# Performance work log

Hardware: AMD Instinct MI355X
Metric: run time of the kernel (lower is better)

Reference implementation:

```python
import math
import jax
import jax.numpy as jnp
from jax import lax

D_MODEL = 1024
BATCH = 4
SEQ = 8192
DEPTH = 2

GRID_W = 64
CTX_LEN = 256

RW_HEADS = 6
RW_HEAD_DIM = 64
RW_WIDTH = 384
RW_DECAY_LORA = 64
RW_AAA_LORA = 64
RW_GATE_LORA = 128
RW_GN_EPS = 64e-5

S5_GROUPS = 16
S5_GROUP_CH = 16
S5_WIDTH = 256
S5_STATE = 64
S5_DT_MIN = 1e-3
S5_DT_MAX = 1e-1

ML_HEADS = 4
ML_HEAD_DIM = 96
ML_WIDTH = 384
ML_CHUNK = 64
ML_EPS = 1e-5

D_FF = 2816
N_BRANCH = 3
N_MOD = 9
LN_EPS = 1e-5
DEEPNORM_ALPHA = (2.0 * DEPTH) ** 0.25
DEEPNORM_BETA = (8.0 * DEPTH) ** -0.25

CONV_COLS = 3 * RW_WIDTH + 2 * ML_WIDTH
IN_SPLITS = (CONV_COLS, ML_WIDTH, ML_WIDTH, 4 * ML_HEADS, S5_WIDTH, RW_DECAY_LORA, RW_AAA_LORA, RW_GATE_LORA, N_BRANCH * D_MODEL)
IN_WIDTH = CONV_COLS + 2 * ML_WIDTH + 4 * ML_HEADS + S5_WIDTH + RW_DECAY_LORA + RW_AAA_LORA + RW_GATE_LORA + N_BRANCH * D_MODEL


def _split(z, sizes):
    parts, start = [], 0
    for s in sizes:
        parts.append(z[..., start:start + s])
        start += s
    return parts


def _standardize(x, eps):
    xf = x.astype(jnp.float32)
    xc = xf - jnp.mean(xf, axis=-1, keepdims=True)
    return xc * lax.rsqrt(jnp.mean(xc * xc, axis=-1, keepdims=True) + eps)


def _post_norm(x, delta, g, b):
    y = _standardize(DEEPNORM_ALPHA * x + delta, LN_EPS) * g.astype(jnp.float32) + b.astype(jnp.float32)
    return y.astype(x.dtype)


def _modulation(cvec, w, b):
    m = jnp.dot(jax.nn.silu(cvec), w) + b
    return jnp.split(m[..., None, :], N_MOD, axis=-1)


def _swiglu(u, wg, wu, wd):
    return jnp.dot(jax.nn.silu(jnp.dot(u, wg)) * jnp.dot(u, wu), wd)


def _ffn_half(x, shift, scale, gate, wg, wu, wd, g, b):
    u = x * (1.0 + scale) + shift
    return _post_norm(x, 0.5 * gate * _swiglu(u, wg, wu, wd), g, b)


def _conv_grid(z, w):
    b, l, ch = z.shape
    rows = l // GRID_W
    y = lax.conv_general_dilated(z.reshape(b, rows, GRID_W, ch), w[:, :, None, :].astype(z.dtype),
                                 window_strides=(1, 1), padding='SAME',
                                 dimension_numbers=('NHWC', 'HWIO', 'NHWC'), feature_group_count=ch)
    return y.reshape(b, l, ch)


def _conv_seq(z, w):
    wr = w[1].astype(z.dtype)
    zp = jnp.pad(z, ((0, 0), (1, 1), (0, 0)))
    return zp[:, :-2] * wr[0] + zp[:, 1:-1] * wr[1] + zp[:, 2:] * wr[2]


def _rwkv7_scan(r, w, k, v, kk, a, s0, reverse):
    def step(s, inp):
        r_t, w_t, k_t, v_t, kk_t, a_t = inp
        sa = jnp.einsum('bhvk,bhk->bhv', s, kk_t)
        s = s * w_t[:, :, None, :] - sa[..., None] * (kk_t * a_t)[:, :, None, :] + v_t[..., None] * k_t[:, :, None, :]
        return s, jnp.einsum('bhvk,bhk->bhv', s, r_t)
    xs = tuple(jnp.moveaxis(t, 1, 0) for t in (r, w, k, v, kk, a))
    s_fin, ys = lax.scan(step, s0, xs, reverse=reverse)
    return jnp.moveaxis(ys, 0, 1), s_fin


def _rwkv7_branch(r, k, v, w_dn, a_dn, g_dn, p, init):
    b, l, _ = r.shape
    f32 = jnp.float32
    hd = lambda t: t.astype(f32).reshape(b, l, RW_HEADS, RW_HEAD_DIM)
    rh, vh = hd(r), hd(v)
    kk = hd(k * p['rw_k_k'])
    kk = kk * lax.rsqrt(jnp.maximum(jnp.sum(kk * kk, axis=-1, keepdims=True), 1e-24))
    g = jnp.dot(jax.nn.sigmoid(g_dn), p['rw_g_up'])
    r_k = p['rw_r_k'].astype(f32)
    y_sum, bonus, finals = None, None, []
    for d, rev in enumerate((False, True)):
        w_log = -jax.nn.softplus(-(p['rw_w0'][d] + jnp.dot(jnp.tanh(w_dn), p['rw_w_up'][d]))) - 0.5
        decay = jnp.exp(-jnp.exp(w_log.astype(f32)))
        a = jax.nn.sigmoid(p['rw_a0'][d] + jnp.dot(a_dn, p['rw_a_up'][d]))
        k_d = hd(k * (1.0 + (a - 1.0) * p['rw_k_a']))
        s0 = jnp.zeros((b, RW_HEADS, RW_HEAD_DIM, RW_HEAD_DIM), f32) if init is None else init[d]
        y_d, s_d = _rwkv7_scan(rh, hd(decay), k_d, vh, kk, hd(a), s0, rev)
        bonus_d = jnp.sum(rh * k_d * r_k, axis=-1, keepdims=True) * vh
        y_sum = y_d if y_sum is None else y_sum + y_d
        bonus = bonus_d if bonus is None else bonus + bonus_d
        finals.append(s_d)
    y = _standardize(y_sum, RW_GN_EPS).reshape(b, l, RW_WIDTH) * p['rw_gn_g'].astype(f32) + p['rw_gn_b'].astype(f32)
    y = (y + bonus.reshape(b, l, RW_WIDTH)) * g
    return y.astype(r.dtype), finals


def _diag_combine(e1, e2):
    a1, b1 = e1
    a2, b2 = e2
    return a1 * a2, a2 * b1 + b2


def _s5_direction(ug, a_re, a_im, log_dt, b_re, b_im, c_re, c_im, x0, reverse):
    f32 = jnp.float32
    lam = lax.complex(jnp.minimum(a_re.astype(f32), -1e-4), a_im.astype(f32))
    a_bar = jnp.exp(lam * jnp.exp(log_dt.astype(f32))[:, None])
    b_bar = ((a_bar - 1.0) / lam)[..., None] * lax.complex(b_re.astype(f32), b_im.astype(f32))
    bu = jnp.einsum('blgh,gnh->blgn', ug.astype(jnp.complex64), b_bar)
    if reverse:
        bu = bu[:, ::-1]
    if x0 is not None:
        bu = bu.at[:, 0].add(a_bar * x0)
    a_seq = jnp.broadcast_to(a_bar, (1,) + bu.shape[1:])
    _, xs = lax.associative_scan(_diag_combine, (a_seq, bu), axis=1)
    y = jnp.einsum('blgn,ghn->blgh', xs, lax.complex(c_re.astype(f32), c_im.astype(f32))).real
    if reverse:
        y = y[:, ::-1]
    return y, xs[:, -1]


def _s5_branch(u, p, init):
    b, l, _ = u.shape
    f32 = jnp.float32
    ug = u.astype(f32).reshape(b, l, S5_GROUPS, S5_GROUP_CH)
    y = ug * p['s5_d'].astype(f32).reshape(S5_GROUPS, S5_GROUP_CH)
    finals = []
    for d, rev in enumerate((False, True)):
        y_d, x_d = _s5_direction(ug, p['s5_a_re'][d], p['s5_a_im'][d], p['s5_log_dt'][d],
                                 p['s5_b_re'][d], p['s5_b_im'][d], p['s5_c_re'][d], p['s5_c_im'][d],
                                 None if init is None else init[d], rev)
        y = y + y_d
        finals.append(x_d)
    y = jax.nn.gelu(y.reshape(b, l, S5_WIDTH))
    y = y * jax.nn.sigmoid(jnp.dot(y, p['s5_glu_w'].astype(f32)) + p['s5_glu_b'].astype(f32))
    return y.astype(u.dtype), finals


def _mlstm_direction(q, k, v, ig, fg, state0, reverse):
    if reverse:
        q, k, v, ig, fg = (t[:, ::-1] for t in (q, k, v, ig, fg))
    b, l, h, dh = q.shape
    nc = l // ML_CHUNK

    def chunks(t):
        t = t.reshape((b, nc, ML_CHUNK) + t.shape[2:])
        return jnp.moveaxis(jnp.moveaxis(t, 1, 0), 3, 2)

    lower_tri = jnp.tril(jnp.ones((ML_CHUNK, ML_CHUNK), dtype=bool))

    def step(carry, inp):
        c_prev, n_prev, m_prev = carry
        qc, kc, vc, ic, fc = inp
        bcum = jnp.cumsum(fc, axis=-1)
        logd = jnp.where(lower_tri, bcum[..., :, None] - bcum[..., None, :] + ic[..., None, :], -jnp.inf)
        log_inter = bcum + m_prev[..., None]
        m = jnp.maximum(log_inter, jnp.max(logd, axis=-1))
        inter = jnp.exp(log_inter - m)
        s = jnp.einsum('bhjd,bhsd->bhjs', qc, kc) * jnp.exp(logd - m[..., None])
        num = inter[..., None] * jnp.einsum('bhvk,bhjk->bhjv', c_prev, qc) + jnp.einsum('bhjs,bhsv->bhjv', s, vc)
        den = inter * jnp.einsum('bhk,bhjk->bhj', n_prev, qc) + jnp.sum(s, axis=-1)
        hc = num / jnp.maximum(jnp.abs(den), jnp.exp(-m))[..., None]
        b_last = bcum[..., -1]
        log_w = b_last[..., None] - bcum + ic
        m_new = jnp.maximum(b_last + m_prev, jnp.max(log_w, axis=-1))
        wgt = jnp.exp(log_w - m_new[..., None])
        dec = jnp.exp(b_last + m_prev - m_new)
        c_new = dec[..., None, None] * c_prev + jnp.einsum('bhs,bhsv,bhsk->bhvk', wgt, vc, kc)
        n_new = dec[..., None] * n_prev + jnp.einsum('bhs,bhsk->bhk', wgt, kc)
        return (c_new, n_new, m_new), hc

    state, hs = lax.scan(step, state0, tuple(chunks(t) for t in (q, k, v, ig, fg)))
    hs = jnp.moveaxis(jnp.moveaxis(hs, 2, 3), 0, 1).reshape(b, l, h, dh)
    if reverse:
        hs = hs[:, ::-1]
    return hs, state


def _mlstm_branch(q, k, v, o, gl, p, init):
    b, l, _ = q.shape
    f32 = jnp.float32
    hd = lambda t: t.astype(f32).reshape(b, l, ML_HEADS, ML_HEAD_DIM)
    qh = hd(jax.nn.silu(q))
    kh = hd(jax.nn.silu(k)) * (ML_HEAD_DIM ** -0.5)
    vh = hd(v)
    gates = gl.astype(f32).reshape(b, l, 2, 2, ML_HEADS) + p['ml_gate_b'].astype(f32)
    h_sum, finals = None, []
    for d, rev in enumerate((False, True)):
        if init is None:
            s0 = (jnp.zeros((b, ML_HEADS, ML_HEAD_DIM, ML_HEAD_DIM), f32),
                  jnp.zeros((b, ML_HEADS, ML_HEAD_DIM), f32),
                  jnp.zeros((b, ML_HEADS), f32))
        else:
            s0 = init[d]
        h_d, s_d = _mlstm_direction(qh, kh, vh, gates[:, :, d, 0], jax.nn.log_sigmoid(gates[:, :, d, 1]), s0, rev)
# ... rest of the reference not shown
```

## Files before the change

kernel.hip:

```cpp
#include <hip/hip_runtime.h>
#include <hip/hip_cooperative_groups.h>
#include <cstdio>
namespace cg = cooperative_groups;

typedef unsigned short bf16_t;
typedef _Float16 hf;
typedef hf hf4 __attribute__((ext_vector_type(4)));
typedef hf hf8 __attribute__((ext_vector_type(8)));
typedef __attribute__((ext_vector_type(8))) short bf16x8;
typedef __attribute__((ext_vector_type(4))) float f32x4;
typedef unsigned int u32x4 __attribute__((ext_vector_type(4)));

#define M_LAT 32768
#define M_ALL 33792
#define NTHR 256
#define LDS_BYTES 73728
#define ALPHA 1.41421356237f

#define W_GU0 0
#define W_D0 5767168
#define W_GU1 8650752
#define W_D1 14417920
#define W_IN 17301504
#define W_WUP0 23740416
#define W_WUP1 23764992
#define W_AUP0 23789568
#define W_AUP1 23814144
#define W_GUP 23838720
#define W_GLU 23887872
#define W_UPRW 23953408
#define W_UPS5 24346624
#define W_UPML 24608768
#define W_OUT 25001984
#define W_TOTAL 26050560

struct P {
  const float* in[40];
  float* out; float* sctx; float* mod;
  bf16_t* U; bf16_t* Y; bf16_t* W; char* R; unsigned* bar;
};

__device__ __forceinline__ int get_tid() { int t = __builtin_amdgcn_workitem_id_x(); asm volatile("" : "+v"(t)); return t; }
__device__ __forceinline__ bf16_t f2bf(float f) { return __builtin_bit_cast(unsigned short, (_Float16)f); }
__device__ __forceinline__ float bf2f(bf16_t h) { return (float)__builtin_bit_cast(_Float16, h); }
__device__ __forceinline__ float sigmoidf_(float x) { return __builtin_amdgcn_rcpf(1.f + __expf(-x)); }
__device__ __forceinline__ float tanhf_(float x) { return 1.f - 2.f * __builtin_amdgcn_rcpf(1.f + __expf(2.f * x)); }
__device__ __forceinline__ float siluf_(float x) { return x * __builtin_amdgcn_rcpf(1.f + __expf(-x)); }
__device__ __forceinline__ float* srow(const P& p, int m) { return m < M_LAT ? p.out + (size_t)m * 1024 : p.sctx + (size_t)(m - M_LAT) * 1024; }
__device__ __forceinline__ const float* modp(const P& p, int l, int m, int k) { int mv = m < M_LAT ? (m >> 13) : 4; return p.mod + (size_t)(l * 5 + mv) * 9216 + k * 1024; }
template <int C> __device__ __forceinline__ float dppf(float x) { return __int_as_float(__builtin_amdgcn_update_dpp(0, __float_as_int(x), C, 0xf, 0xf, false)); }
__device__ __forceinline__ float rowsum16(float x) { x += dppf<0x128>(x); x += dppf<0x124>(x); x += dppf<0x122>(x); x += dppf<0x121>(x); return x; }
__device__ __forceinline__ float wavesum(float x) { for (int o = 32; o > 0; o >>= 1) x += __shfl_xor(x, o); return x; }

template <int NB>
__device__ __forceinline__ void gemm_main_t(const bf16_t* __restrict__ A, int lda, const bf16_t* __restrict__ B, int ldb, int K,
                                          f32x4 (&acc)[4][NB], char* lds) {
  const int tid = get_tid(), lane = tid & 63, wid = tid >> 6, wr = wid >> 1, wc = wid & 1;
  const int fr = lane & 15, fq = lane >> 4;
  const int sr = tid >> 3, skc = tid & 7;
  const bf16_t* ga = A + (size_t)sr * lda + skc * 8;
  const bf16_t* gb = B + (size_t)sr * ldb + skc * 8;
  u32x4 ra0[4], rb0[NB], ra1[4], rb1[NB];
  const int soff = sr * 144 + skc * 16;
  const int nk = K >> 6;
  const int aoff = (wr * 64 + fr) * 144 + fq * 16;
  const int boff = 18432 + (wc * (NB * 16) + fr) * 144 + fq * 16;
#define G_LOAD(RA, RB, kt) { _Pragma("unroll") for (int i = 0; i < 4; ++i) { RA[i] = *(const u32x4*)(ga + (size_t)(i * 32) * lda + (kt) * 64); if (i < NB) RB[i] = *(const u32x4*)(gb + (size_t)(i * 32) * ldb + (kt) * 64); } }
#define G_STORE(RA, RB, buf) { char* d_ = lds + (buf) * 36864 + soff; _Pragma("unroll") for (int i = 0; i < 4; ++i) { *(u32x4*)(d_ + i * 32 * 144) = RA[i]; if (i < NB) *(u32x4*)(d_ + 18432 + i * 32 * 144) = RB[i]; } }
#define G_COMP(buf) { const char* cur = lds + (buf) * 36864; _Pragma("unroll") for (int ks = 0; ks < 2; ++ks) { hf8 af[4], bfr[NB]; \
    _Pragma("unroll") for (int m = 0; m < 4; ++m) af[m] = *(const hf8*)(cur + aoff + m * 16 * 144 + ks * 64); \
    _Pragma("unroll") for (int n = 0; n < NB; ++n) bfr[n] = *(const hf8*)(cur + boff + n * 16 * 144 + ks * 64); \
    _Pragma("unroll") for (int m = 0; m < 4; ++m) _Pragma("unroll") for (int n = 0; n < NB; ++n) acc[m][n] = __builtin_amdgcn_mfma_f32_16x16x32_f16(af[m], bfr[n], acc[m][n], 0, 0, 0); } }
  G_LOAD(ra0, rb0, 0)
  { const int k1 = nk > 1 ? 1 : 0; G_LOAD(ra1, rb1, k1) }
  G_STORE(ra0, rb0, 0)
  __syncthreads();
  for (int kt = 0; kt < nk; kt += 2) {
    { const int k2 = kt + 2 < nk ? kt + 2 : nk - 1; G_LOAD(ra0, rb0, k2) }
    G_COMP(0)
    G_STORE(ra1, rb1, 1)
    __syncthreads();
    { const int k3 = kt + 3 < nk ? kt + 3 : nk - 1; G_LOAD(ra1, rb1, k3) }
    if (kt + 1 < nk) G_COMP(1)
    G_STORE(ra0, rb0, 0)
    __syncthreads();
  }
}
__device__ __forceinline__ void gemm_main(const bf16_t* __restrict__ A, int lda, const bf16_t* __restrict__ B, int ldb, int K, f32x4 (&acc)[4][4], char* lds) {
  gemm_main_t<4>(A, lda, B, ldb, K, acc, lds);
}
template <int KT>
__device__ __forceinline__ void gemm_small_t(const bf16_t* __restrict__ A, int lda, const bf16_t* __restrict__ B, int ldb, f32x4 (&acc)[4][4], char* lds) {
  const int tid = get_tid(), lane = tid & 63, wid = tid >> 6, wr = wid >> 1, wc = wid & 1;
  const int fr = lane & 15, fq = lane >> 4;
  const int sr = tid >> 3, skc = tid & 7;
  const bf16_t* ga = A + (size_t)sr * lda + skc * 8;
  const bf16_t* gb = B + (size_t)sr * ldb + skc * 8;
  const int soff = sr * 144 + skc * 16;
  const int aoff = (wr * 64 + fr) * 144 + fq * 16;
  const int boff = 18432 + (wc * 64 + fr) * 144 + fq * 16;
  u32x4 ra[KT][4], rb[KT][4];
#pragma unroll
  for (int kt = 0; kt < KT; ++kt)
#pragma unroll
    for (int i = 0; i < 4; ++i) { ra[kt][i] = *(const u32x4*)(ga + (size_t)(i * 32) * lda + kt * 64); rb[kt][i] = *(const u32x4*)(gb + (size_t)(i * 32) * ldb + kt * 64); }
#pragma unroll
  for (int kt = 0; kt < KT; ++kt)
#pragma unroll
    for (int i = 0; i < 4; ++i) { *(u32x4*)(lds + kt * 36864 + soff + i * 32 * 144) = ra[kt][i]; *(u32x4*)(lds + kt * 36864 + 18432 + soff + i * 32 * 144) = rb[kt][i]; }
  __syncthreads();
#pragma unroll
  for (int kt = 0; kt < KT; ++kt) {
    const char* cur = lds + kt * 36864;
#pragma unroll
    for (int ks = 0; ks < 2; ++ks) {
      hf8 af[4], bfr[4];
#pragma unroll
      for (int m = 0; m < 4; ++m) af[m] = *(const hf8*)(cur + aoff + m * 16 * 144 + ks * 64);
#pragma unroll
      for (int n = 0; n < 4; ++n) bfr[n] = *(const hf8*)(cur + boff + n * 16 * 144 + ks * 64);
#pragma unroll
      for (int m = 0; m < 4; ++m)
#pragma unroll
        for (int n = 0; n < 4; ++n) acc[m][n] = __builtin_amdgcn_mfma_f32_16x16x32_f16(bfr[n], af[m], acc[m][n], 0, 0, 0);
    }
  }
  __syncthreads();
}

template <int SM>
__device__ __forceinline__ bool tile_map_sm(int b, int nb, int it, int Mt, int Nt, int SN, int& tm, int& tn) {
  const int xcd = b & 7, li = b >> 3, nloc = nb >> 3;
  const int T = SM * SN; const int nsn = Nt / SN; const int nsuper = (Mt / SM) * nsn;
  const int o = li + it * nloc; const int k = o / T, w = o - k * T;
  const int s = xcd + 8 * k;
  if (s >= nsuper) return false;
  const int sm = s / nsn, sn = s - sm * nsn;
  tm = sm * SM + (w % SM); tn = sn * SN + (w / SM);
  return true;
}
__device__ __forceinline__ bool tile_map_v(int b, int nb, int it, int Mt, int Nt, int SN, int& tm, int& tn) {
  const int nsn = Nt / SN;
  if (nsn * (Mt >> 3) % 8 == 0 || nsn >= 8) return tile_map_sm<8>(b, nb, it, Mt, Nt, SN, tm, tn);
  return tile_map_sm<1>(b, nb, it, Mt, Nt, SN, tm, tn);
}
__device__ __forceinline__ bool tile_map(int it, int Mt, int Nt, int SN, int& tm, int& tn) { return tile_map_v(blockIdx.x, gridDim.x, it, Mt, Nt, SN, tm, tn); }
#define ZERO_ACC(a) _Pragma("unroll") for (int m_ = 0; m_ < 4; ++m_) _Pragma("unroll") for (int n_ = 0; n_ < 4; ++n_) a[m_][n_] = (f32x4){0.f, 0.f, 0.f, 0.f};
#define EPI_VARS const int tid = get_tid(), lane = tid & 63, wid = tid >> 6, wr = wid >> 1, wc = wid & 1, fr = lane & 15, fq = lane >> 4; (void)wr; (void)wc; (void)fr; (void)fq;
#define EPI_ROW_BEGIN(m0) _Pragma("unroll") for (int m = 0; m < 4; ++m) _Pragma("unroll") for (int j = 0; j < 4; ++j) { const int row = (m0) + wr * 64 + m * 16 + fq * 4 + j; (void)row;
#define EPI_COL_BEGIN(n0) _Pragma("unroll") for (int n = 0; n < 4; ++n) { const int col = (n0) + wc * 64 + n * 16 + fr; const float val = acc[m][n][j]; (void)col; (void)val;
#define EPI_COL_END }
#define EPI_ROW_END }
#define EPI_BEGIN(m0, n0) EPI_ROW_BEGIN(m0) EPI_COL_BEGIN(n0)
#define EPI_END } }

struct Job { const float* src; int K, N; int dst; int mode; };
__device__ __forceinline__ Job get_job(const P& p, int l, int j) {
  Job r; r.mode = 0;
  switch (j) {
    case 0: r.src = p.in[8] + (size_t)(l * 2 + 0) * 1024 * 2816; r.K = 1024; r.N = 2816; r.dst = W_GU0; r.mode = 1; break;
    case 1: r.src = p.in[9] + (size_t)(l * 2 + 0) * 1024 * 2816; r.K = 1024; r.N = 2816; r.dst = W_GU0; r.mode = 2; break;
    case 2: r.src = p.in[10] + (size_t)(l * 2 + 0) * 2816 * 1024; r.K = 2816; r.N = 1024; r.dst = W_D0; break;
    case 3: r.src = p.in[8] + (size_t)(l * 2 + 1) * 1024 * 2816; r.K = 1024; r.N = 2816; r.dst = W_GU1; r.mode = 1; break;
    case 4: r.src = p.in[9] + (size_t)(l * 2 + 1) * 1024 * 2816; r.K = 1024; r.N = 2816; r.dst = W_GU1; r.mode = 2; break;
    case 5: r.src = p.in[10] + (size_t)(l * 2 + 1) * 2816 * 1024; r.K = 2816; r.N = 1024; r.dst = W_D1; break;
    case 6: r.src = p.in[11] + (size_t)l * 1024 * 6288; r.K = 1024; r.N = 6288; r.dst = W_IN; break;
    case 7: r.src = p.in[14] + (size_t)(l * 2 + 0) * 64 * 384; r.K = 64; r.N = 384; r.dst = W_WUP0; break;
    case 8: r.src = p.in[14] + (size_t)(l * 2 + 1) * 64 * 384; r.K = 64; r.N = 384; r.dst = W_WUP1; break;
    case 9: r.src = p.in[16] + (size_t)(l * 2 + 0) * 64 * 384; r.K = 64; r.N = 384; r.dst = W_AUP0; break;
    case 10: r.src = p.in[16] + (size_t)(l * 2 + 1) * 64 * 384; r.K = 64; r.N = 384; r.dst = W_AUP1; break;
// ... 41 lines not shown
  const int tid = get_tid();
  int ntiles[NJOBS]; int total = 0;
#pragma unroll
  for (int j = 0; j < NJOBS; ++j) { Job jb = get_job(p, l, j); ntiles[j] = (jb.K >> 6) * ((jb.N + 63) >> 6); total += ntiles[j]; }
  const int nmod = with_mod ? 288 : 0;
  float* tile = (float*)lds;
  for (int t = blockIdx.x; t < total + nmod; t += gridDim.x) {
    if (t < nmod) { mod_task(p, t, lds); continue; }
    int tt = t - nmod; int j = 0;
#pragma unroll
    for (int q = 0; q < NJOBS; ++q) { if (j == q && tt >= ntiles[q]) { tt -= ntiles[q]; j = q + 1; } }
    Job jb = get_job(p, l, j);
    const int nkt = jb.K >> 6;
    const int k0 = (tt % nkt) * 64, n0 = (tt / nkt) * 64;
    {
      const int c = tid & 63, r0 = tid >> 6;
      const bool ok = (n0 + c) < jb.N;
#pragma unroll
      for (int i = 0; i < 16; ++i) { int r = r0 + i * 4; tile[r * 65 + c] = ok ? jb.src[(size_t)(k0 + r) * jb.N + n0 + c] : 0.f; }
    }
    __syncthreads();
    {
      const int nn = tid >> 2, q = tid & 3; const int n = n0 + nn;
      if (n < jb.N) {
        int drow = n;
        if (jb.mode == 1) drow = (n >> 5) * 64 + (n & 31);
        else if (jb.mode == 2) drow = (n >> 5) * 64 + 32 + (n & 31);
        bf16_t* d = p.W + jb.dst + (size_t)drow * jb.K + k0 + q * 16;
        unsigned pk[8];
#pragma unroll
        for (int i = 0; i < 8; ++i) { unsigned lo = f2bf(tile[(q * 16 + 2 * i) * 65 + nn]); unsigned hi = f2bf(tile[(q * 16 + 2 * i + 1) * 65 + nn]); pk[i] = lo | (hi << 16); }
        *(uint4*)d = make_uint4(pk[0], pk[1], pk[2], pk[3]);
        *(uint4*)(d + 8) = make_uint4(pk[4], pk[5], pk[6], pk[7]);
      }
    }
    __syncthreads();
  }
}

__device__ __forceinline__ void ph_rows(const P& p, int mode, int l, int ln_idx, int Mrows, bool writeU, int ul, int ks) {
  const int lane = get_tid() & 63, wid = get_tid() >> 6;
  const int nw = gridDim.x * 4;
  const float* g = p.in[6] + (size_t)(l * 3 + ln_idx) * 1024;
  const float* b = p.in[7] + (size_t)(l * 3 + ln_idx) * 1024;
  for (int m = blockIdx.x * 4 + wid; m < Mrows; m += nw) {
    float* s = srow(p, m);
    const float* src = s;
    if (mode == 0) src = m < M_LAT ? p.in[0] + (size_t)m * 1024 : p.in[2] + (size_t)(m - M_LAT) * 1024;
    float4 v[4];
#pragma unroll
    for (int i = 0; i < 4; ++i) v[i] = *(const float4*)(src + lane * 4 + i * 256);
    if (mode == 1) {
      float sum = 0;
#pragma unroll
      for (int i = 0; i < 4; ++i) sum += v[i].x + v[i].y + v[i].z + v[i].w;
      sum = wavesum(sum);
      const float mean = sum * (1.f / 1024.f);
      float sq = 0;
#pragma unroll
      for (int i = 0; i < 4; ++i) { v[i].x -= mean; v[i].y -= mean; v[i].z -= mean; v[i].w -= mean; sq += v[i].x * v[i].x + v[i].y * v[i].y + v[i].z * v[i].z + v[i].w * v[i].w; }
      sq = wavesum(sq);
      const float rstd = rsqrtf(sq * (1.f / 1024.f) + 1e-5f);
#pragma unroll
      for (int i = 0; i < 4; ++i) {
        float4 gg = *(const float4*)(g + lane * 4 + i * 256), bb = *(const float4*)(b + lane * 4 + i * 256);
        v[i].x = v[i].x * rstd * gg.x + bb.x; v[i].y = v[i].y * rstd * gg.y + bb.y; v[i].z = v[i].z * rstd * gg.z + bb.z; v[i].w = v[i].w * rstd * gg.w + bb.w;
      }
    }
#pragma unroll
    for (int i = 0; i < 4; ++i) *(float4*)(s + lane * 4 + i * 256) = v[i];
    if (writeU) {
      const float* sh = modp(p, ul, m, ks); const float* scl = modp(p, ul, m, ks + 1);
#pragma unroll
      for (int i = 0; i < 4; ++i) {
        float4 a = *(const float4*)(sh + lane * 4 + i * 256), c = *(const float4*)(scl + lane * 4 + i * 256);
        unsigned lo = f2bf(v[i].x * (1.f + c.x) + a.x) | ((unsigned)f2bf(v[i].y * (1.f + c.y) + a.y) << 16);
        unsigned hi = f2bf(v[i].z * (1.f + c.z) + a.z) | ((unsigned)f2bf(v[i].w * (1.f + c.w) + a.w) << 16);
        *(uint2*)(p.U + (size_t)m * 1024 + lane * 4 + i * 256) = make_uint2(lo, hi);
      }
    }
  }
}

__device__ __forceinline__ void ph_ffn_up(const P& p, int s, int Mt, char* lds) {
  EPI_VARS
  bf16_t* HM = (bf16_t*)p.R;
  const bf16_t* Wt = p.W + (s ? W_GU1 : W_GU0);
  const int ntile = Mt * 44;
  for (int it = 0;; ++it) {
    int tm, tn; if (!tile_map(it, Mt, 44, 4, tm, tn)) break; const int m0 = tm * 128, n0 = tn * 128;
    f32x4 acc[4][4]; ZERO_ACC(acc)
    gemm_main(p.U + (size_t)m0 * 1024, 1024, Wt + (size_t)n0 * 1024, 1024, 1024, acc, lds);
    const int hb = ((n0 + wc * 64) >> 6) * 32;
#pragma unroll
    for (int m = 0; m < 4; ++m)
#pragma unroll
      for (int n = 0; n < 2; ++n)
#pragma unroll
        for (int j = 0; j < 4; ++j) {
          const int row = m0 + wr * 64 + m * 16 + fq * 4 + j; const int hc = hb + n * 16 + fr;
          HM[(size_t)row * 2816 + hc] = f2bf(siluf_(acc[m][n][j]) * acc[m][n + 2][j]);
        }
  }
}
__device__ __forceinline__ void ph_ffn_down(const P& p, int l, int s, int Mt, char* lds) {
  EPI_VARS
  const bf16_t* HM = (const bf16_t*)p.R;
  const bf16_t* Wt = p.W + (s ? W_D1 : W_D0);
  const int gk = s ? 8 : 2;
  const int ntile = Mt * 8;
  for (int it = 0;; ++it) {
    int tm, tn; if (!tile_map(it, Mt, 8, 8, tm, tn)) break; const int m0 = tm * 128, n0 = tn * 128;
    f32x4 acc[4][4]; ZERO_ACC(acc)
    gemm_main(HM + (size_t)m0 * 2816, 2816, Wt + (size_t)n0 * 2816, 2816, 2816, acc, lds);
    EPI_ROW_BEGIN(m0)
      float* sp = srow(p, row) + n0 + wc * 64 + fr; const float* gp = modp(p, l, row, gk) + n0 + wc * 64 + fr;
#pragma unroll
      for (int n = 0; n < 4; ++n) sp[n * 16] = ALPHA * sp[n * 16] + 0.5f * gp[n * 16] * acc[m][n][j];
    EPI_ROW_END
  }
}

#define RW_ZRW(p) ((hf*)(p).R)
#define RW_RKV(p) (RW_ZRW(p) + (size_t)M_ALL * 1152)
#define RW_LA(p) ((bf16_t*)(RW_RKV(p) + (size_t)M_ALL * 1152))
#define RW_KK(p) ((hf*)(RW_LA(p) + (size_t)M_ALL * 256))
#define RW_KD(p) (RW_KK(p) + (size_t)M_ALL * 384)
#define RW_KA(p) (RW_KD(p) + (size_t)2 * M_ALL * 384)
#define RW_YR(p) (RW_KA(p) + (size_t)2 * M_ALL * 384)

#define S5_ZH(p) ((hf*)RW_LA(p))
#define S5_YG(p) ((p).W + W_GU0)
#define S5_E(p) ((float2*)((p).R + (size_t)M_ALL * 9728))
#define S5_X(p) S5_E(p)

#define ML_Z(p) ((hf*)(p).R)
#define ML_GL(p) ((float*)(ML_Z(p) + (size_t)M_ALL * 1536))
#define ML_QK(p) ((hf*)(ML_GL(p) + (size_t)M_ALL * 16))
#define ML_DC(p) ((float*)(ML_QK(p) + (size_t)M_ALL * 768))
#define ML_DN(p) (ML_DC(p) + (size_t)4224 * 9216)
#define ML_SC(p) (ML_DN(p) + (size_t)4224 * 96)
#define ML_MP(p) (ML_SC(p) + (size_t)4224 * 2)

__device__ __forceinline__ void ph_z_rw(const P& p, char* lds) {
  EPI_VARS
  hf* ZRW = RW_ZRW(p); bf16_t* LA = RW_LA(p);
  const int Mt = 264; const int ntile = Mt * 11;
  for (int it = 0;; ++it) {
    int tm, tn; if (!tile_map(it, Mt, 11, 11, tm, tn)) break; const int m0 = tm * 128;
    const int wrow = tn < 9 ? tn * 128 : 2960 + (tn - 9) * 128;
    f32x4 acc[4][4]; ZERO_ACC(acc)
    gemm_main(p.U + (size_t)m0 * 1024, 1024, p.W + W_IN + (size_t)wrow * 1024, 1024, 1024, acc, lds);
    if (tn < 9) {
      EPI_BEGIN(m0, tn * 128)
        ZRW[(size_t)row * 1152 + col] = (hf)val;
      EPI_END
    } else {
      EPI_BEGIN(m0, (tn - 9) * 128)
        float o = col < 64 ? tanhf_(val) : (col < 128 ? val : sigmoidf_(val));
        LA[(size_t)row * 256 + col] = f2bf(o);
      EPI_END
    }
  }
}
__device__ __forceinline__ void ph_z_s5(const P& p, char* lds, int vb, int nvb) {
  EPI_VARS
  hf* Z = S5_ZH(p);
  const int Mt = 264;
  for (int it = 0;; ++it) {
    int tm, tn; if (!tile_map_v(vb, nvb, it, Mt, 2, 2, tm, tn)) break; const int m0 = tm * 128;
    f32x4 acc[4][4]; ZERO_ACC(acc)
    gemm_main(p.U + (size_t)m0 * 1024, 1024, p.W + W_IN + (size_t)(2704 + tn * 128) * 1024, 1024, 1024, acc, lds);
    EPI_BEGIN(m0, tn * 128)
      Z[(size_t)row * 256 + col] = (hf)val;
    EPI_END
  }
}
__device__ __forceinline__ void ph_z_ml(const P& p, char* lds) {
  EPI_VARS
  hf* Z = ML_Z(p); float* GL = ML_GL(p);
  const int Mt = 264; const int ntile = Mt * 13;
  for (int it = 0;; ++it) {
    int tm, tn; if (!tile_map(it, Mt, 13, 13, tm, tn)) break; const int m0 = tm * 128;
    f32x4 acc[4][4]; ZERO_ACC(acc)
    gemm_main(p.U + (size_t)m0 * 1024, 1024, p.W + W_IN + (size_t)(1152 + tn * 128) * 1024, 1024, 1024, acc, lds);
    if (tn < 12) {
      EPI_BEGIN(m0, tn * 128)
        Z[(size_t)row * 1536 + col] = (hf)val;
      EPI_END
    } else {
      EPI_BEGIN(m0, 0)
        if (col < 16) GL[(size_t)row * 16 + col] = val;
      EPI_END
    }
  }
}

template <int which>
__device__ __forceinline__ void ph_conv(const P& p, int l) {
  constexpr int nch = which == 0 ? 144 : 96;
  constexpr int ldin = which == 0 ? 1152 : 1536;
  constexpr int cbase = which == 0 ? 0 : 1152;
  const hf* Zin = which == 0 ? RW_ZRW(p) : ML_Z(p);
  const float* cw = p.in[12] + (size_t)l * 9 * 1920;
  const unsigned total = (unsigned)(M_ALL / 4) * nch;
  for (unsigned idx = blockIdx.x * NTHR + get_tid(); idx < (total + 63u) / 64u * 64u; idx += gridDim.x * NTHR) {
    const bool act = idx < total;
    const int tg = act ? (int)(idx / (unsigned)nch) : 0; const int ch = act ? (int)(idx % (unsigned)nch) : 0; const int c0 = ch * 8;
    const int m0 = tg * 4;
    float o[4][8];
#pragma unroll
    for (int t = 0; t < 4; ++t)
#pragma unroll
      for (int i = 0; i < 8; ++i) o[t][i] = 0.f;
    const bool lat = m0 < M_LAT;
    const int bb = m0 >> 13, tt = lat ? (m0 & 8191) : ((m0 - M_LAT) & 255);
    const int gr = tt >> 6, gc0 = lat ? (tt & 63) : tt;
    const int ncol = lat ? 64 : 256;
#pragma unroll
    for (int dr = -1; dr <= 1; ++dr) {
      const int rr = gr + dr;
      const bool rowok = lat ? (rr >= 0 && rr < 128) : (dr == 0);
      if (!rowok) continue;
      const float* w = cw + ((dr + 1) * 3) * 1920 + cbase + c0;
      float wv[3][8];
#pragma unroll
      for (int k = 0; k < 3; ++k) { const float4 a = *(const float4*)(w + k * 1920), b = *(const float4*)(w + k * 1920 + 4);
        wv[k][0] = a.x; wv[k][1] = a.y; wv[k][2] = a.z; wv[k][3] = a.w; wv[k][4] = b.x; wv[k][5] = b.y; wv[k][6] = b.z; wv[k][7] = b.w; }
      const int mrow = lat ? ((bb << 13) + rr * 64) : (m0 - gc0);
#pragma unroll
      for (int cc = 0; cc < 6; ++cc) {
        const int col = gc0 - 1 + cc;
        if (col < 0 || col >= ncol) continue;
        const hf8 z = *(const hf8*)(Zin + (size_t)(mrow + col) * ldin + c0);
        float zf[8];
#pragma unroll
        for (int i = 0; i < 8; ++i) zf[i] = (float)z[i];
#pragma unroll
        for (int t = 0; t < 4; ++t) {
          const int k = cc - t;
          if (k >= 0 && k < 3) {
#pragma unroll
            for (int i = 0; i < 8; ++i) o[t][i] += zf[i] * wv[k][i];
          }
        }
      }
    }
#pragma unroll
    for (int t = 0; t < 4; ++t) {
      const int m = m0 + t;
      if (which == 0) {
        const bool isk = act && (c0 >= 384) && (c0 < 768);
        float kkv[8]; float ss = 0.f;
        if (isk) {
          const float* kkw = p.in[18] + (size_t)l * 384 + (c0 - 384);
#pragma unroll
          for (int i = 0; i < 8; ++i) { kkv[i] = o[t][i] * kkw[i]; ss += kkv[i] * kkv[i]; }
        } else {
#pragma unroll
          for (int i = 0; i < 8; ++i) kkv[i] = 0.f;
        }
        ss += __shfl_xor(ss, 1); ss += __shfl_xor(ss, 2); ss += __shfl_xor(ss, 4);
        if (act) {
          hf8 ov;
#pragma unroll
          for (int i = 0; i < 8; ++i) ov[i] = (hf)o[t][i];
          *(hf8*)(RW_RKV(p) + (size_t)m * 1152 + c0) = ov;
          if (isk) {
            const float rn = rsqrtf(fmaxf(ss, 1e-24f));
            hf8 kv;
#pragma unroll
            for (int i = 0; i < 8; ++i) kv[i] = (hf)(kkv[i] * rn);
            *(hf8*)(RW_KK(p) + (size_t)m * 384 + (c0 - 384)) = kv;
          }
        }
      } else if (act) {
        const float sc = c0 >= 384 ? 0.10206207261596575f : 1.f;
        hf8 ov;
// ... 506 lines not shown
#pragma unroll
        for (int n = 0; n < 4; ++n) {
          const int s = n * 16 + fr; const float bs = bcd[s] - icd[s];
#pragma unroll
          for (int jj = 0; jj < 4; ++jj) {
            const int j = wid * 16 + fq * 4 + jj;
            const bool valid = d == 0 ? (s <= j) : (s >= j);
            const float val = valid ? sacc[n][jj] * __expf(bcd[j] - bs - mr[j]) : 0.f;
            rs[jj] += val;
            *(hf*)(ps + j * MLS + s * 2) = (hf)val;
          }
        }
        __syncthreads();
#pragma unroll
        for (int jj = 0; jj < 4; ++jj) {
          const float r = rowsum16(rs[jj]);
          const int j = wid * 16 + fq * 4 + jj;
          if (fr == 0) den[j] = inter[j] * nq[j] + r;
        }
      }
      f32x4 acc[6];
#pragma unroll
      for (int n = 0; n < 6; ++n) acc[n] = (f32x4){0.f, 0.f, 0.f, 0.f};
#pragma unroll
      for (int kk = 0; kk < 3; ++kk) {
        const hf8 af = *(const hf8*)(qs + (wid * 16 + fr) * MLQ + kk * 64 + fq * 16);
#pragma unroll
        for (int n = 0; n < 6; ++n) {
          const hf8 bf = *(const hf8*)(cs + (n * 16 + fr) * MLQ + kk * 64 + fq * 16);
          acc[n] = __builtin_amdgcn_mfma_f32_16x16x32_f16(af, bf, acc[n], 0, 0, 0);
        }
      }
#pragma unroll
      for (int jj = 0; jj < 4; ++jj) { const float it = inter[wid * 16 + fq * 4 + jj];
#pragma unroll
        for (int n = 0; n < 6; ++n) acc[n][jj] *= it; }
#pragma unroll
      for (int kk = 0; kk < 2; ++kk) {
        const hf8 af = *(const hf8*)(ps + (wid * 16 + fr) * MLS + kk * 64 + fq * 16);
#pragma unroll
        for (int n = 0; n < 6; ++n) {
          const hf8 bf = *(const hf8*)(vt + (n * 16 + fr) * MLS + kk * 64 + fq * 16);
          acc[n] = __builtin_amdgcn_mfma_f32_16x16x32_f16(af, bf, acc[n], 0, 0, 0);
        }
      }
      __syncthreads();
#pragma unroll
      for (int jj = 0; jj < 4; ++jj) {
        const int j = wid * 16 + fq * 4 + jj;
        const float dn = 1.f / fmaxf(fabsf(den[j]), __expf(-mr[j]));
#pragma unroll
        for (int n = 0; n < 6; ++n) hs[n][jj] += acc[n][jj] * dn;
      }
    }
#pragma unroll
    for (int jj = 0; jj < 4; ++jj) {
      const int m = m0 + wid * 16 + fq * 4 + jj;
      const hf* op = Z + (size_t)m * 1536 + 1152 + h * 96 + fr;
      float x[6]; float s = 0.f;
#pragma unroll
      for (int n = 0; n < 6; ++n) { x[n] = sigmoidf_((float)op[n * 16]) * hs[n][jj]; s += x[n]; }
      s = rowsum16(s);
      const float mean = s * (1.f / 96.f);
      float q = 0.f;
#pragma unroll
      for (int n = 0; n < 6; ++n) { x[n] -= mean; q += x[n] * x[n]; }
      q = rowsum16(q);
      const float rsd = rsqrtf(q * (1.f / 96.f) + 1e-5f);
      const float* ng = p.in[34] + (size_t)l * 384 + h * 96 + fr;
      bf16_t* yp = p.Y + (size_t)m * 1024 + 640 + h * 96 + fr;
#pragma unroll
      for (int n = 0; n < 6; ++n) yp[n * 16] = f2bf(x[n] * rsd * ng[n * 16]);
    }
    __syncthreads();
  }
}

#define MG_YM(p) ((bf16_t*)(p).R)
#define MG_G3(p) (MG_YM(p) + (size_t)M_ALL * 1024)
__device__ __forceinline__ void ph_gates(const P& p, int l, int Mt, char* lds) {
  EPI_VARS
  bf16_t* G3 = MG_G3(p);
  const float* gbias = p.in[38] + (size_t)l * 3072;
  const int ntile = Mt * 24;
  for (int it = 0;; ++it) {
    int tm, tn; if (!tile_map(it, Mt, 24, 8, tm, tn)) break; const int m0 = tm * 128, n0 = tn * 128;
    f32x4 acc[4][4]; ZERO_ACC(acc)
    gemm_main(p.U + (size_t)m0 * 1024, 1024, p.W + W_IN + (size_t)(3216 + n0) * 1024, 1024, 1024, acc, lds);
    EPI_BEGIN(m0, n0)
      G3[(size_t)row * 3072 + col] = f2bf(sigmoidf_(val + gbias[col]));
    EPI_END
  }
}
__device__ __forceinline__ void ph_merge(const P& p, int l, int Mt, char* lds) {
  EPI_VARS
  bf16_t* YM = MG_YM(p); const bf16_t* G3 = MG_G3(p);
  const int ntile = Mt * 16;
  for (int it = 0;; ++it) {
    int tm, tn; if (!tile_map(it, Mt, 16, 8, tm, tn)) break; const int m0 = tm * 128, n0 = tn * 64;
    f32x4 yacc[4][2];
#pragma unroll
    for (int m = 0; m < 4; ++m) { yacc[m][0] = (f32x4){0.f, 0.f, 0.f, 0.f}; yacc[m][1] = (f32x4){0.f, 0.f, 0.f, 0.f}; }
#pragma unroll 1
    for (int br = 0; br < 3; ++br) {
      f32x4 acc[4][2];
#pragma unroll
      for (int m = 0; m < 4; ++m) { acc[m][0] = (f32x4){0.f, 0.f, 0.f, 0.f}; acc[m][1] = (f32x4){0.f, 0.f, 0.f, 0.f}; }
      const int kb = br == 1 ? 256 : 384; const int yoff = br == 0 ? 0 : (br == 1 ? 384 : 640);
      const int woff = br == 0 ? W_UPRW : (br == 1 ? W_UPS5 : W_UPML);
      gemm_main_t<2>(p.Y + (size_t)m0 * 1024 + yoff, 1024, p.W + woff + (size_t)n0 * kb, kb, kb, acc, lds);
      EPI_ROW_BEGIN(m0)
        const bf16_t* gp = G3 + (size_t)row * 3072 + br * 1024 + n0 + wc * 32 + fr;
#pragma unroll
        for (int n = 0; n < 2; ++n) yacc[m][n][j] += bf2f(gp[n * 16]) * acc[m][n][j];
      EPI_ROW_END
    }
    EPI_ROW_BEGIN(m0)
      bf16_t* yp = YM + (size_t)row * 1024 + n0 + wc * 32 + fr;
#pragma unroll
      for (int n = 0; n < 2; ++n) yp[n * 16] = f2bf(yacc[m][n][j]);
    EPI_ROW_END
  }
}
__device__ __forceinline__ void ph_wout(const P& p, int l, int Mt, char* lds) {
  EPI_VARS
  const bf16_t* YM = (const bf16_t*)p.R;
  const int ntile = Mt * 8;
  for (int it = 0;; ++it) {
    int tm, tn; if (!tile_map(it, Mt, 8, 8, tm, tn)) break; const int m0 = tm * 128, n0 = tn * 128;
    f32x4 acc[4][4]; ZERO_ACC(acc)
    gemm_main(YM + (size_t)m0 * 1024, 1024, p.W + W_OUT + (size_t)n0 * 1024, 1024, 1024, acc, lds);
    EPI_ROW_BEGIN(m0)
      float* sp = srow(p, row) + n0 + wc * 64 + fr; const float* gp = modp(p, l, row, 5) + n0 + wc * 64 + fr;
#pragma unroll
      for (int n = 0; n < 4; ++n) sp[n * 16] = ALPHA * sp[n * 16] + gp[n * 16] * acc[m][n][j];
    EPI_ROW_END
  }
}

#define XB_TMO      128
#define XB_XCNT(j)  (256  + 64 * (j))
#define XB_XSUB(j)  (1280 + 64 * (j))
#define XB_XGEN(j)  (2304 + 64 * (j))
#define XB_TOP      3328
#define XB_TOPGEN   3392
#define XCD_BAR_WORDS 3456
#define XB_SPIN_CAP (1u << 18)
#define LAS __attribute__((address_space(3)))

__device__ __forceinline__ unsigned xb_ld(unsigned* p)              { return __hip_atomic_load(p, __ATOMIC_RELAXED, __HIP_MEMORY_SCOPE_AGENT); }
__device__ __forceinline__ unsigned xb_add(unsigned* p, unsigned v) { return __hip_atomic_fetch_add(p, v, __ATOMIC_RELAXED, __HIP_MEMORY_SCOPE_AGENT); }
__device__ __forceinline__ unsigned xb_xcc_id() { return (unsigned)__builtin_amdgcn_s_getreg((3 << 11) | 20) & 0xFu; }
#define XB_SPIN(cond, bar) do { unsigned _sp = 0; while (cond) { __builtin_amdgcn_s_sleep(1); \
    if ((++_sp & 255u) == 0u) { if (xb_ld(&(bar)[XB_TMO])) break; if (_sp > XB_SPIN_CAP) { atomicAdd(&(bar)[XB_TMO], 1u); break; } } } } while (0)

struct XcdBarrier {
    unsigned* bar; unsigned x;
    volatile LAS unsigned* st;
};

__device__ __forceinline__ XcdBarrier xcd_barrier_post(unsigned* bar, volatile LAS unsigned* st) {
    XcdBarrier b; b.bar = bar; b.x = xb_xcc_id(); b.st = st;
    if (__builtin_amdgcn_workitem_id_x() == 0) (void)xb_add(&bar[XB_XCNT(b.x)], 1u);
    return b;
}
__device__ __forceinline__ void xcd_barrier_complete(unsigned* bar, unsigned x, unsigned& nloc, unsigned& nx) {
    const unsigned G = gridDim.x * gridDim.y * gridDim.z;
    unsigned sum, cnt, mine, sp = 0u;
    for (;;) {
        sum = 0u; cnt = 0u; mine = 0u;
#pragma unroll
        for (unsigned j = 0; j < 16; ++j) { const unsigned c = xb_ld(&bar[XB_XCNT(j)]); sum += c; cnt += (c > 0u) ? 1u : 0u; mine = (j == x) ? c : mine; }
        if (sum == G) break;
        __builtin_amdgcn_s_sleep(1);
        if ((++sp & 255u) == 0u) { if (xb_ld(&bar[XB_TMO])) break; if (sp > XB_SPIN_CAP) { atomicAdd(&bar[XB_TMO], 1u); break; } }
    }
    nloc = mine > 0u ? mine : 1u; nx = cnt > 0u ? cnt : 1u;
}

__device__ __forceinline__ void xcd_barrier(const XcdBarrier& b) {
    asm volatile("s_waitcnt vmcnt(0)" ::: "memory");
    __syncthreads();
    if (__builtin_amdgcn_workitem_id_x() == 0) {
        unsigned* bar = b.bar;
        __builtin_amdgcn_s_waitcnt(0);
        unsigned nloc = b.st[0], nx = b.st[1];
        if (nloc == 0u) { xcd_barrier_complete(bar, b.x, nloc, nx); b.st[0] = nloc; b.st[1] = nx; }
        const unsigned old = xb_add(&bar[XB_XSUB(b.x)], 1u);
        const unsigned gen = old / nloc;
        if (old + 1u == (gen + 1u) * nloc) {
            __builtin_amdgcn_fence(__ATOMIC_RELEASE, "agent");
            asm volatile("s_waitcnt vmcnt(0)" ::: "memory");
            const unsigned og = xb_add(&bar[XB_TOP], 1u);
            const unsigned tg = og / nx;
            if (og + 1u == (tg + 1u) * nx) xb_add(&bar[XB_TOPGEN], 1u);
            else XB_SPIN(xb_ld(&bar[XB_TOPGEN]) == tg, bar);
            __builtin_amdgcn_fence(__ATOMIC_ACQUIRE, "agent");
            xb_add(&bar[XB_XGEN(b.x)], 1u);
            asm volatile("s_waitcnt vmcnt(0)" ::: "memory");
        } else {
            XB_SPIN(xb_ld(&bar[XB_XGEN(b.x)]) == gen, bar);
            __builtin_amdgcn_fence(__ATOMIC_ACQUIRE, "agent");
            asm volatile("s_waitcnt vmcnt(0)" ::: "memory");
        }
    }
    __syncthreads();
}


#define SYNC xcd_barrier(xb); asm volatile("" : "+s"(l));
__global__ void __launch_bounds__(NTHR, 2) mega(P pv) {
#define p pv
  __shared__ __attribute__((aligned(16))) char lds[LDS_BYTES];
  __shared__ uint4 xb_words;
  cg::grid_group grid = cg::this_grid();
  {
    const int t0 = __builtin_amdgcn_workitem_id_x();
    if (blockIdx.x == 0) for (int i = t0; i < 4096; i += NTHR) pv.bar[i] = 0u;
    if (t0 == 0) xb_words = make_uint4(0u, 0u, 0u, 0u);
    __threadfence();
// ... 69 lines not shown
```

Baseline: 10.33 ms.

## Prefetch next tile's operands during GEMM tail in persistent tile loops

Adds a streaming GEMM variant that, during the last K-steps of the current tile, issues global loads for the first two K-slices of the next tile the block will process, carrying them in registers across tile iterations. The six dense GEMM phases now use this through a macro that computes the next tile mapping ahead of time. The goal is to hide the pipeline prologue latency at each tile boundary. It adds register pressure, and the final LDS store of prefetched data happens before the epilogue, which relies on the existing barriers for correctness.

After: 10.11 ms. -2.1%, faster.

```diff
diff --git a/kernel.hip b/kernel.hip
--- a/kernel.hip
+++ b/kernel.hip
@@ -86,6 +86,40 @@
     __syncthreads();
   }
 }
+__device__ __forceinline__ void gemm_stream(const bf16_t* __restrict__ A, int lda, const bf16_t* __restrict__ B, int ldb, int K,
+                                            const bf16_t* __restrict__ An, const bf16_t* __restrict__ Bn, bool first,
+                                            f32x4 (&acc)[4][4], char* lds, u32x4 (&ra1)[4], u32x4 (&rb1)[4]) {
+  constexpr int NB = 4;
+  const int tid = get_tid(), lane = tid & 63, wid = tid >> 6, wr = wid >> 1, wc = wid & 1;
+  const int fr = lane & 15, fq = lane >> 4;
+  const int sr = tid >> 3, skc = tid & 7;
+  const bf16_t* ga = A + (size_t)sr * lda + skc * 8;
+  const bf16_t* gb = B + (size_t)sr * ldb + skc * 8;
+  const bf16_t* gan = An + (size_t)sr * lda + skc * 8;
+  const bf16_t* gbn = Bn + (size_t)sr * ldb + skc * 8;
+  u32x4 ra0[4], rb0[NB];
+  const int soff = sr * 144 + skc * 16;
+  const int nk = K >> 6;
+  const int aoff = (wr * 64 + fr) * 144 + fq * 16;
+  const int boff = 18432 + (wc * (NB * 16) + fr) * 144 + fq * 16;
+#define GS_LOAD(RA, RB, pa, pb, kt) { _Pragma("unroll") for (int i = 0; i < 4; ++i) { RA[i] = *(const u32x4*)((pa) + (size_t)(i * 32) * lda + (kt) * 64); RB[i] = *(const u32x4*)((pb) + (size_t)(i * 32) * ldb + (kt) * 64); } }
+  if (first) {
+    GS_LOAD(ra0, rb0, ga, gb, 0)
+    GS_LOAD(ra1, rb1, ga, gb, 1)
+    G_STORE(ra0, rb0, 0)
+    __syncthreads();
+  }
+  for (int kt = 0; kt < nk; kt += 2) {
+    if (kt + 2 < nk) { GS_LOAD(ra0, rb0, ga, gb, kt + 2) } else { GS_LOAD(ra0, rb0, gan, gbn, 0) }
+    G_COMP(0)
+    G_STORE(ra1, rb1, 1)
+    __syncthreads();
+    if (kt + 3 < nk) { GS_LOAD(ra1, rb1, ga, gb, kt + 3) } else { GS_LOAD(ra1, rb1, gan, gbn, 1) }
+    G_COMP(1)
+    G_STORE(ra0, rb0, 0)
+    __syncthreads();
+  }
+}
 __device__ __forceinline__ void gemm_main(const bf16_t* __restrict__ A, int lda, const bf16_t* __restrict__ B, int ldb, int K, f32x4 (&acc)[4][4], char* lds) {
   gemm_main_t<4>(A, lda, B, ldb, K, acc, lds);
 }
@@ -293,15 +327,22 @@
   }
 }
 
+
+#define STREAM_BEGIN(Mt_, Nt_, SN_, APTR, BPTR, LDA_, LDB_, K_) { \
+    u32x4 pr_a[4], pr_b[4]; bool first_ = true; int tm, tn; bool have_ = tile_map(0, Mt_, Nt_, SN_, tm, tn); \
+    for (int it = 0; have_; ++it) { int tm2, tn2; const bool have2_ = tile_map(it + 1, Mt_, Nt_, SN_, tm2, tn2); \
+      const int tmn = have2_ ? tm2 : tm, tnn = have2_ ? tn2 : tn; \
+      f32x4 acc[4][4]; ZERO_ACC(acc) \
+      { const bf16_t* a_cur = APTR; const bf16_t* b_cur = BPTR; \
+        const bf16_t* a_nxt; const bf16_t* b_nxt; { const int tm = tmn, tn = tnn; (void)tm; (void)tn; a_nxt = APTR; b_nxt = BPTR; } \
+        gemm_stream(a_cur, LDA_, b_cur, LDB_, K_, a_nxt, b_nxt, first_, acc, lds, pr_a, pr_b); first_ = false; }
+#define STREAM_END tm = tm2; tn = tn2; have_ = have2_; } }
 __device__ __forceinline__ void ph_ffn_up(const P& p, int s, int Mt, char* lds) {
   EPI_VARS
   bf16_t* HM = (bf16_t*)p.R;
   const bf16_t* Wt = p.W + (s ? W_GU1 : W_GU0);
-  const int ntile = Mt * 44;
-  for (int it = 0;; ++it) {
-    int tm, tn; if (!tile_map(it, Mt, 44, 4, tm, tn)) break; const int m0 = tm * 128, n0 = tn * 128;
-    f32x4 acc[4][4]; ZERO_ACC(acc)
-    gemm_main(p.U + (size_t)m0 * 1024, 1024, Wt + (size_t)n0 * 1024, 1024, 1024, acc, lds);
+  STREAM_BEGIN(Mt, 44, 4, (p.U + (size_t)(tm * 128) * 1024), (Wt + (size_t)(tn * 128) * 1024), 1024, 1024, 1024)
+    const int m0 = tm * 128, n0 = tn * 128;
     const int hb = ((n0 + wc * 64) >> 6) * 32;
 #pragma unroll
     for (int m = 0; m < 4; ++m)
@@ -312,24 +353,21 @@
           const int row = m0 + wr * 64 + m * 16 + fq * 4 + j; const int hc = hb + n * 16 + fr;
           HM[(size_t)row * 2816 + hc] = f2bf(siluf_(acc[m][n][j]) * acc[m][n + 2][j]);
         }
-  }
+  STREAM_END
 }
 __device__ __forceinline__ void ph_ffn_down(const P& p, int l, int s, int Mt, char* lds) {
   EPI_VARS
   const bf16_t* HM = (const bf16_t*)p.R;
   const bf16_t* Wt = p.W + (s ? W_D1 : W_D0);
   const int gk = s ? 8 : 2;
-  const int ntile = Mt * 8;
-  for (int it = 0;; ++it) {
-    int tm, tn; if (!tile_map(it, Mt, 8, 8, tm, tn)) break; const int m0 = tm * 128, n0 = tn * 128;
-    f32x4 acc[4][4]; ZERO_ACC(acc)
-    gemm_main(HM + (size_t)m0 * 2816, 2816, Wt + (size_t)n0 * 2816, 2816, 2816, acc, lds);
+  STREAM_BEGIN(Mt, 8, 8, (HM + (size_t)(tm * 128) * 2816), (Wt + (size_t)(tn * 128) * 2816), 2816, 2816, 2816)
+    const int m0 = tm * 128, n0 = tn * 128;
     EPI_ROW_BEGIN(m0)
       float* sp = srow(p, row) + n0 + wc * 64 + fr; const float* gp = modp(p, l, row, gk) + n0 + wc * 64 + fr;
 #pragma unroll
       for (int n = 0; n < 4; ++n) sp[n * 16] = ALPHA * sp[n * 16] + 0.5f * gp[n * 16] * acc[m][n][j];
     EPI_ROW_END
-  }
+  STREAM_END
 }
 
 #define RW_ZRW(p) ((hf*)(p).R)
@@ -356,12 +394,9 @@
 __device__ __forceinline__ void ph_z_rw(const P& p, char* lds) {
   EPI_VARS
   hf* ZRW = RW_ZRW(p); bf16_t* LA = RW_LA(p);
-  const int Mt = 264; const int ntile = Mt * 11;
-  for (int it = 0;; ++it) {
-    int tm, tn; if (!tile_map(it, Mt, 11, 11, tm, tn)) break; const int m0 = tm * 128;
-    const int wrow = tn < 9 ? tn * 128 : 2960 + (tn - 9) * 128;
-    f32x4 acc[4][4]; ZERO_ACC(acc)
-    gemm_main(p.U + (size_t)m0 * 1024, 1024, p.W + W_IN + (size_t)wrow * 1024, 1024, 1024, acc, lds);
+  const int Mt = 264;
+  STREAM_BEGIN(Mt, 11, 11, (p.U + (size_t)(tm * 128) * 1024), (p.W + W_IN + (size_t)(tn < 9 ? tn * 128 : 2960 + (tn - 9) * 128) * 1024), 1024, 1024, 1024)
+    const int m0 = tm * 128;
     if (tn < 9) {
       EPI_BEGIN(m0, tn * 128)
         ZRW[(size_t)row * 1152 + col] = (hf)val;
@@ -372,7 +407,7 @@
         LA[(size_t)row * 256 + col] = f2bf(o);
       EPI_END
     }
-  }
+  STREAM_END
 }
 __device__ __forceinline__ void ph_z_s5(const P& p, char* lds, int vb, int nvb) {
   EPI_VARS
@@ -390,11 +425,9 @@
 __device__ __forceinline__ void ph_z_ml(const P& p, char* lds) {
   EPI_VARS
   hf* Z = ML_Z(p); float* GL = ML_GL(p);
-  const int Mt = 264; const int ntile = Mt * 13;
-  for (int it = 0;; ++it) {
-    int tm, tn; if (!tile_map(it, Mt, 13, 13, tm, tn)) break; const int m0 = tm * 128;
-    f32x4 acc[4][4]; ZERO_ACC(acc)
-    gemm_main(p.U + (size_t)m0 * 1024, 1024, p.W + W_IN + (size_t)(1152 + tn * 128) * 1024, 1024, 1024, acc, lds);
+  const int Mt = 264;
+  STREAM_BEGIN(Mt, 13, 13, (p.U + (size_t)(tm * 128) * 1024), (p.W + W_IN + (size_t)(1152 + tn * 128) * 1024), 1024, 1024, 1024)
+    const int m0 = tm * 128;
     if (tn < 12) {
       EPI_BEGIN(m0, tn * 128)
         Z[(size_t)row * 1536 + col] = (hf)val;
@@ -404,7 +437,7 @@
         if (col < 16) GL[(size_t)row * 16 + col] = val;
       EPI_END
     }
-  }
+  STREAM_END
 }
 
 template <int which>
@@ -1077,15 +1110,12 @@
   EPI_VARS
   bf16_t* G3 = MG_G3(p);
   const float* gbias = p.in[38] + (size_t)l * 3072;
-  const int ntile = Mt * 24;
-  for (int it = 0;; ++it) {
-    int tm, tn; if (!tile_map(it, Mt, 24, 8, tm, tn)) break; const int m0 = tm * 128, n0 = tn * 128;
-    f32x4 acc[4][4]; ZERO_ACC(acc)
-    gemm_main(p.U + (size_t)m0 * 1024, 1024, p.W + W_IN + (size_t)(3216 + n0) * 1024, 1024, 1024, acc, lds);
+  STREAM_BEGIN(Mt, 24, 8, (p.U + (size_t)(tm * 128) * 1024), (p.W + W_IN + (size_t)(3216 + tn * 128) * 1024), 1024, 1024, 1024)
+    const int m0 = tm * 128, n0 = tn * 128;
     EPI_BEGIN(m0, n0)
       G3[(size_t)row * 3072 + col] = f2bf(sigmoidf_(val + gbias[col]));
     EPI_END
-  }
+  STREAM_END
 }
 __device__ __forceinline__ void ph_merge(const P& p, int l, int Mt, char* lds) {
   EPI_VARS
@@ -1120,17 +1150,14 @@
 __device__ __forceinline__ void ph_wout(const P& p, int l, int Mt, char* lds) {
   EPI_VARS
   const bf16_t* YM = (const bf16_t*)p.R;
-  const int ntile = Mt * 8;
-  for (int it = 0;; ++it) {
-    int tm, tn; if (!tile_map(it, Mt, 8, 8, tm, tn)) break; const int m0 = tm * 128, n0 = tn * 128;
-    f32x4 acc[4][4]; ZERO_ACC(acc)
-    gemm_main(YM + (size_t)m0 * 1024, 1024, p.W + W_OUT + (size_t)n0 * 1024, 1024, 1024, acc, lds);
+  STREAM_BEGIN(Mt, 8, 8, (YM + (size_t)(tm * 128) * 1024), (p.W + W_OUT + (size_t)(tn * 128) * 1024), 1024, 1024, 1024)
+    const int m0 = tm * 128, n0 = tn * 128;
     EPI_ROW_BEGIN(m0)
       float* sp = srow(p, row) + n0 + wc * 64 + fr; const float* gp = modp(p, l, row, 5) + n0 + wc * 64 + fr;
 #pragma unroll
       for (int n = 0; n < 4; ++n) sp[n * 16] = ALPHA * sp[n * 16] + gp[n * 16] * acc[m][n][j];
     EPI_ROW_END
-  }
+  STREAM_END
 }
 
 #define XB_TMO      128
```
